# Kernel tuning notes

Hardware: AMD Instinct MI355X
Metric: run time of the kernel (lower is better)

## Reference

```python
"""Two layers of a hybrid diffusion / flow-matching backbone over latent tokens.

Inputs:
  x      (BATCH, SEQ, D_MODEL)     noisy latent tokens, flattened grid (row = t // GRID_W, col = t % GRID_W)
  c      (BATCH, D_MODEL)          per-sample conditioning vector (timestep + pooled condition)
  ctx    (BATCH, CTX_LEN, D_MODEL) context tokens, an un-noised prefix through the same trunk weights
  c_ctx  (D_MODEL,)                learned constant conditioning vector for context tokens
  + per-layer parameters stacked along a leading DEPTH axis.
Output:
  (BATCH, SEQ, D_MODEL) latent stream after the final RMSNorm.

Each layer: adaLN-modulated RMSNorm -> one combined input projection whose columns feed three
parallel token mixers (2-D Fourier mixing, 2-D neighbourhood attention with context keys,
chunked spatial-gating MLP) plus per-channel merge gates -> per-branch projections to D_MODEL,
sigmoid-gated sum, one output projection -> gated residual; then adaLN-modulated RMSNorm ->
gated MLP with a centred depthwise convolution -> gated residual.
"""
import jax, jax.numpy as jnp
from jax import lax
import numpy as np

D_MODEL = 2048
BATCH = 4
SEQ = 4096
DEPTH = 2

GRID_W = 64
CTX_LEN = 256
HEAD_DIM = 128
F_GROUPS = 4
F_W = F_GROUPS * HEAD_DIM
NA_HEADS = 8
NA_W = NA_HEADS * HEAD_DIM
NA_KH = 8
NA_KW = 16
C_GROUPS = 4
C_W = C_GROUPS * HEAD_DIM
CHUNK = 128
D_FF = 5632
CONV_W = 3
EPS = 1e-6
NEG_INF = -1e30

OFF_F = 0
OFF_Q = OFF_F + F_W
OFF_K = OFF_Q + NA_W
OFF_V = OFF_K + NA_W
OFF_C = OFF_V + NA_W
OFF_GATE = OFF_C + 2 * C_W
IN_W = OFF_GATE + 3 * D_MODEL


def rms_norm(x, w):
    x32 = x.astype(jnp.float32)
    y = x32 * lax.rsqrt(jnp.mean(x32 * x32, axis=-1, keepdims=True) + EPS)
    return (y * w.astype(jnp.float32)).astype(x.dtype)


def modulate(h, shift, scale):
    return h * (1 + scale) + shift


def split_proj(p):
    return (p[..., OFF_F:OFF_Q], p[..., OFF_Q:OFF_K], p[..., OFF_K:OFF_V],
            p[..., OFF_V:OFF_C], p[..., OFF_C:OFF_GATE], p[..., OFF_GATE:])


def fourier_mix(xf):
    b, n, _ = xf.shape
    xg = xf.astype(jnp.float32).reshape(b, n, F_GROUPS, HEAD_DIM)
    y = jnp.fft.fftn(xg, axes=(1, 3), norm="ortho").real
    return y.reshape(b, n, F_W).astype(xf.dtype)


def spatial_gating(z, norm_w, ws, bs):
    b, n, _ = z.shape
    z = jax.nn.gelu(z, approximate=False)
    u, v = jnp.split(z, 2, axis=-1)
    v32 = v.astype(jnp.float32).reshape(b, n, C_GROUPS, HEAD_DIM)
    v32 = (v32 - v32.mean(-1, keepdims=True)) * lax.rsqrt(v32.var(-1, keepdims=True) + EPS)
    vn = (v32.reshape(b, n, C_W) * norm_w.astype(jnp.float32)).astype(z.dtype)
    vc = vn.reshape(b, n // CHUNK, CHUNK, C_GROUPS, HEAD_DIM)
    sp = jnp.einsum('gij,bcjgd->bcigd', ws, vc) + bs.T[:, :, None]
    return u * sp.reshape(b, n, C_W)


def depthwise_conv(x, w, bias):
    n = x.shape[1]
    pad = CONV_W // 2
    xp = jnp.pad(x, ((0, 0), (pad, pad), (0, 0)))
    y = bias
    for tap in range(CONV_W):
        y = y + xp[:, tap:tap + n] * w[tap]
    return y


def conv_ffn(h, w_up, conv_w, conv_b, w_down):
    a, gv = jnp.split(h @ w_up, 2, axis=-1)
    a = depthwise_conv(a, conv_w, conv_b)
    return (jax.nn.silu(a) * gv) @ w_down


def context_attention(q, k, v):
    b, l, _ = q.shape
    qh = q.reshape(b, l, NA_HEADS, HEAD_DIM)
    kh = k.reshape(b, l, NA_HEADS, HEAD_DIM)
    vh = v.reshape(b, l, NA_HEADS, HEAD_DIM)
    s = jnp.einsum('bqhd,bkhd->bhqk', qh, kh, preferred_element_type=jnp.float32) * (HEAD_DIM ** -0.5)
    p = jax.nn.softmax(s, axis=-1).astype(v.dtype)
    return jnp.einsum('bhqk,bkhd->bqhd', p, vh).reshape(b, l, NA_W)


def neighborhood_attention(q, k, v, k_ctx, v_ctx, rpb):
    b, s, _ = q.shape
    rows = s // GRID_W
    kh = min(NA_KH, rows)
    scale = HEAD_DIM ** -0.5
    qg = q.reshape(b, rows, GRID_W, NA_HEADS, HEAD_DIM)
    kg = k.reshape(b, rows, GRID_W, NA_HEADS, HEAD_DIM)
    vg = v.reshape(b, rows, GRID_W, NA_HEADS, HEAD_DIM)
    kc = k_ctx.reshape(b, -1, NA_HEADS, HEAD_DIM)
    vc = v_ctx.reshape(b, -1, NA_HEADS, HEAD_DIM)
    cols = np.arange(GRID_W)
    c_start = np.clip(cols - NA_KW // 2, 0, GRID_W - NA_KW)
    col_in = (cols[None, :] >= c_start[:, None]) & (cols[None, :] < c_start[:, None] + NA_KW)
    dc_idx = np.clip(cols[None, :] - cols[:, None] + NA_KW - 1, 0, 2 * NA_KW - 2)

    def row_block(r):
        r_start = jnp.clip(r - kh // 2, 0, rows - kh)
        k_blk = lax.dynamic_slice_in_dim(kg, r_start, kh, axis=1)
        v_blk = lax.dynamic_slice_in_dim(vg, r_start, kh, axis=1)
        q_row = lax.dynamic_index_in_dim(qg, r, axis=1, keepdims=False)
        s_win = jnp.einsum('bqhd,bkwhd->bhqkw', q_row, k_blk,
                           preferred_element_type=jnp.float32) * scale
        dr_idx = r_start + jnp.arange(kh) - r + NA_KH - 1
        bias = rpb[:, dr_idx[None, :, None], dc_idx[:, None, :]]
        s_win = jnp.where(col_in[:, None, :], s_win + bias.astype(jnp.float32), NEG_INF)
        s_ctx = jnp.einsum('bqhd,blhd->bhql', q_row, kc,
                           preferred_element_type=jnp.float32) * scale
        scores = jnp.concatenate([s_win.reshape(b, NA_HEADS, GRID_W, kh * GRID_W), s_ctx], axis=-1)
        p = jax.nn.softmax(scores, axis=-1).astype(v.dtype)
        p_win = p[..., :kh * GRID_W].reshape(b, NA_HEADS, GRID_W, kh, GRID_W)
        p_ctx = p[..., kh * GRID_W:]
        return (jnp.einsum('bhqkw,bkwhd->bqhd', p_win, v_blk)
                + jnp.einsum('bhql,blhd->bqhd', p_ctx, vc))

    out = lax.map(row_block, jnp.arange(rows))
    return jnp.moveaxis(out, 0, 1).reshape(b, s, NA_W)


def gated_merge(f, att, z, gates, norm_w, ws, bs, w_f_out, w_na_out, w_c_out, w_o):
    a_f = fourier_mix(f) @ w_f_out
    a_na = att @ w_na_out
    a_c = spatial_gating(z, norm_w, ws, bs) @ w_c_out
    g_f, g_na, g_c = jnp.split(jax.nn.sigmoid(gates), 3, axis=-1)
    return (g_f * a_f + g_na * a_na + g_c * a_c) @ w_o


def setup_inputs(seed: int = 0) -> dict:
    key = jax.random.key(seed)
    ks = jax.random.split(key, 24)
    f32 = jnp.float32
    nrm = lambda k, shape, s: jax.random.normal(k, shape, f32) * s
    d = D_MODEL
    return {
        "x": nrm(ks[0], (BATCH, SEQ, d), 1.0),
        "c": nrm(ks[1], (BATCH, d), 1.0),
        "ctx": nrm(ks[2], (BATCH, CTX_LEN, d), 1.0),
        "c_ctx": nrm(ks[3], (d,), 1.0),
        "ada_w": nrm(ks[4], (DEPTH, d, 6 * d), 0.5 * d ** -0.5),
        "ada_b": nrm(ks[5], (DEPTH, 6 * d), 0.01),
        "norm1_w": 1.0 + nrm(ks[6], (DEPTH, d), 0.02),
        "norm2_w": 1.0 + nrm(ks[7], (DEPTH, d), 0.02),
        "w_in": nrm(ks[8], (DEPTH, d, IN_W), d ** -0.5),
        "na_rpb": nrm(ks[9], (DEPTH, NA_HEADS, 2 * NA_KH - 1, 2 * NA_KW - 1), 0.1),
        "gmlp_norm_w": 1.0 + nrm(ks[10], (DEPTH, C_W), 0.02),
        "gmlp_ws": nrm(ks[11], (DEPTH, C_GROUPS, CHUNK, CHUNK), CHUNK ** -0.5),
        "gmlp_bs": 1.0 + nrm(ks[12], (DEPTH, C_GROUPS, CHUNK), 0.02),
        "w_f_out": nrm(ks[13], (DEPTH, F_W, d), F_W ** -0.5),
        "w_na_out": nrm(ks[14], (DEPTH, NA_W, d), NA_W ** -0.5),
        "w_c_out": nrm(ks[15], (DEPTH, C_W, d), C_W ** -0.5),
        "w_o": nrm(ks[16], (DEPTH, d, d), d ** -0.5),
        "ffn_up": nrm(ks[17], (DEPTH, d, 2 * D_FF), d ** -0.5),
        "ffn_conv_w": nrm(ks[18], (DEPTH, CONV_W, D_FF), CONV_W ** -0.5),
        "ffn_conv_b": nrm(ks[19], (DEPTH, D_FF), 0.01),
        "ffn_down": nrm(ks[20], (DEPTH, D_FF, d), D_FF ** -0.5),
        "final_norm_w": 1.0 + nrm(ks[21], (d,), 0.02),
    }


def reference(x, c, ctx, c_ctx, ada_w, ada_b, norm1_w, norm2_w, w_in, na_rpb, gmlp_norm_w,
              gmlp_ws, gmlp_bs, w_f_out, w_na_out, w_c_out, w_o, ffn_up, ffn_conv_w, ffn_conv_b,
              ffn_down, final_norm_w):
    xc = ctx
    silu_c = jax.nn.silu(c)
    silu_cc = jax.nn.silu(c_ctx)
    for l in range(DEPTH):
        last = l == DEPTH - 1
        mod_lat = (silu_c @ ada_w[l] + ada_b[l])[:, None, :]
        mod_ctx = silu_cc @ ada_w[l] + ada_b[l]
        sh1, sc1, g1, sh2, sc2, g2 = jnp.split(mod_lat, 6, axis=-1)
        csh1, csc1, cg1, csh2, csc2, cg2 = jnp.split(mod_ctx, 6, axis=-1)
        mix_w = (gmlp_norm_w[l], gmlp_ws[l], gmlp_bs[l], w_f_out[l], w_na_out[l], w_c_out[l], w_o[l])
        ffn_w = (ffn_up[l], ffn_conv_w[l], ffn_conv_b[l], ffn_down[l])

        hc = modulate(rms_norm(xc, norm1_w[l]), csh1, csc1)
        if last:
            k_ctx, v_ctx = jnp.split(hc @ w_in[l][:, OFF_K:OFF_C], 2, axis=-1)
        else:
            f_c, q_c, k_ctx, v_ctx, z_c, gate_c = split_proj(hc @ w_in[l])
            att_c = context_attention(q_c, k_ctx, v_ctx)
            xc = xc + cg1 * gated_merge(f_c, att_c, z_c, gate_c, *mix_w)
            hc2 = modulate(rms_norm(xc, norm2_w[l]), csh2, csc2)
            xc = xc + cg2 * conv_ffn(hc2, *ffn_w)

        h = modulate(rms_norm(x, norm1_w[l]), sh1, sc1)
        f, q, k, v, z, gate = split_proj(h @ w_in[l])
        att = neighborhood_attention(q, k, v, k_ctx, v_ctx, na_rpb[l])
        x = x + g1 * gated_merge(f, att, z, gate, *mix_w)
        h2 = modulate(rms_norm(x, norm2_w[l]), sh2, sc2)
        x = x + g2 * conv_ffn(h2, *ffn_w)
    return rms_norm(x, final_norm_w)
```

## Files before the change

kernel.hip:

```cpp
#include <hip/hip_runtime.h>
#include <hip/hip_cooperative_groups.h>
#include <cstdio>
#include <cstdint>
namespace cg = cooperative_groups;

#define LAS __attribute__((address_space(3)))
typedef unsigned short bf16_t;
typedef short bf16x8 __attribute__((ext_vector_type(8)));
typedef float f32x4 __attribute__((ext_vector_type(4)));
typedef float f32x2 __attribute__((ext_vector_type(2)));
typedef unsigned u32x4 __attribute__((ext_vector_type(4)));
typedef unsigned u32x2 __attribute__((ext_vector_type(2)));

constexpr int DM = 2048, MLAT = 16384, MT = 17408;
constexpr int INW = 10752, DFF = 5632, UPW = 11264;
constexpr int OFF_Q = 512, OFF_K = 1536, OFF_V = 2560, OFF_C = 3584, OFF_G = 4608;
constexpr float EPS = 1e-6f;
constexpr size_t MiB = 1u << 20;
constexpr size_t WS_CTL = 0;
constexpr size_t CTL_ZERO_BYTES = 1 * MiB;
constexpr size_t WS_MODS = 4096;
constexpr size_t WS_BAR = 512 * 1024;
constexpr size_t WS_DFTD = 1 * MiB;
constexpr size_t WS_XC = 2 * MiB;
// ... 312 lines not shown
    __device__ __forceinline__ void operator()(AccRef acc, const Unit& u, int wr, int wc) const {
        if (wr != 0) return;
        const int ln_ = fresh_lane(), fr = ln_ & 15, fq = ln_ >> 4;
#pragma unroll
        for (int ai = 0; ai < 2; ++ai)
#pragma unroll
            for (int m = 0; m < 4; ++m) { const int k2 = m * 16 + fr;
#pragma unroll
                for (int bj = 0; bj < 2; ++bj) { const int bc = u.pn * 4 + 2 * bj + (wc >> 1), n1 = 32 * (wc & 1) + 8 * fq;
                    const f32x4 v0 = acc[ai][bj][m][0], v1 = acc[ai][bj][m][1];
                    u32x4 w; w.x = cvt_pk_bf16(v0[0], v0[1]); w.y = cvt_pk_bf16(v0[2], v0[3]); w.z = cvt_pk_bf16(v1[0], v1[1]); w.w = cvt_pk_bf16(v1[2], v1[3]);
                    *(u32x4*)(zb + ((size_t)k2 * 2048 + bc) * 128 + ai * 64 + n1) = w; } }
    }
};
struct EpiFB {
    static constexpr bool PERM = true, CHAIN = false;
    bf16_t* proj;
    __device__ __forceinline__ void operator()(AccRef acc, const Unit& u, int wr, int wc) const {
        if (wr != 0) return;
        const int ln_ = fresh_lane(), fr = ln_ & 15, fq = ln_ >> 4;
        const float sc = 0.0013810679320049757f; const int k2 = u.aux;
#pragma unroll
        for (int m = 0; m < 4; ++m) { const int k = 64 * (m * 16 + fr) + k2;
#pragma unroll
            for (int bj = 0; bj < 2; ++bj) { const int ncol = u.pn * 256 + 128 * bj + 32 * wc + 8 * fq; const int b = ncol >> 9, ch = ncol & 511;
                const f32x4 v0 = acc[0][bj][m][0] * sc, v1 = acc[0][bj][m][1] * sc;
                u32x4 w; w.x = cvt_pk_bf16(v0[0], v0[1]); w.y = cvt_pk_bf16(v0[2], v0[3]); w.z = cvt_pk_bf16(v1[0], v1[1]); w.w = cvt_pk_bf16(v1[2], v1[3]);
                *(u32x4*)(proj + (size_t)(b * 4096 + k) * INW + ch) = w; } }
    }
};
struct EpiF2 {
    static constexpr bool PERM = true, CHAIN = false;
    bf16_t* proj;
    __device__ __forceinline__ void operator()(AccRef acc, const Unit& u, int wr, int wc) const {
        const int ln_ = fresh_lane(), fr = ln_ & 15, fq = ln_ >> 4;
        const int aux = u.aux; const bool isc = aux >= 4; const int rowbase = isc ? MLAT + (aux - 4) * 256 : aux * 4096;
        const float sc = isc ? 0.005524271728019903f : 0.0013810679320049757f;
        const int row0 = rowbase + u.pm * 256 + wr * 64 + fr, col0 = u.pn * 256 + wc * 32 + 8 * fq;
#pragma unroll
        for (int ai = 0; ai < 2; ++ai)
#pragma unroll
            for (int m = 0; m < 4; ++m) { bf16_t* rowp = proj + (size_t)(row0 + ai * 128 + m * 16) * INW + col0;
#pragma unroll
                for (int bj = 0; bj < 2; ++bj) { const f32x4 v0 = acc[ai][bj][m][0] * sc, v1 = acc[ai][bj][m][1] * sc;
                    u32x4 w; w.x = cvt_pk_bf16(v0[0], v0[1]); w.y = cvt_pk_bf16(v0[2], v0[3]); w.z = cvt_pk_bf16(v1[0], v1[1]); w.w = cvt_pk_bf16(v1[2], v1[3]);
                    *(u32x4*)(rowp + bj * 128) = w; } }
    }
};
typedef f32x4 (&AccMut)[2][2][4][2];
struct EpiBranch {
    static constexpr bool PERM = false, CHAIN = true;
    const bf16_t* proj; bf16_t* merged;
    __device__ __forceinline__ void operator()(AccMut acc, const Unit& u, int wr, int wc) const {
        const int ln_ = fresh_lane(), fr = ln_ & 15, fq = ln_ >> 4;
        const int br = u.aux; const int col0 = u.pn * 256 + wc * 32 + 4 * fq;
#pragma unroll
        for (int ai = 0; ai < 2; ++ai)
#pragma unroll
            for (int m = 0; m < 4; ++m) { const size_t row = (size_t)(u.pm * 256 + ai * 128 + wr * 64 + m * 16 + fr);
#pragma unroll
                for (int bj = 0; bj < 2; ++bj)
#pragma unroll
                    for (int n = 0; n < 2; ++n) { const int col = col0 + bj * 128 + n * 16;
                        const bf16_t* gp = proj + row * INW + OFF_G + br * DM + col;
                        const u32x2 gw = *(const u32x2*)gp; const f32x4 g = (f32x4){bflo(gw.x), bfhi(gw.x), bflo(gw.y), bfhi(gw.y)};
                        if (br < 2) { const u32x2 hw = *(const u32x2*)(gp + DM);
                            const f32x4 r = (f32x4){__builtin_amdgcn_rcpf(fmaxf(bflo(hw.x), 1e-30f)), __builtin_amdgcn_rcpf(fmaxf(bfhi(hw.x), 1e-30f)), __builtin_amdgcn_rcpf(fmaxf(bflo(hw.y), 1e-30f)), __builtin_amdgcn_rcpf(fmaxf(bfhi(hw.y), 1e-30f))};
                            acc[ai][bj][m][n] = acc[ai][bj][m][n] * (g * r); }
                        else { const f32x4 v = acc[ai][bj][m][n] * g; u32x2 w; w.x = cvt_pk_bf16(v[0], v[1]); w.y = cvt_pk_bf16(v[2], v[3]); *(u32x2*)(merged + row * DM + col) = w; } } }
    }
};
struct EpiResid {
    static constexpr bool PERM = false, CHAIN = false;
    const float* src_lat; const float* src_ctx; float* dst_lat; float* dst_ctx; const float* gate;
    __device__ __forceinline__ void operator()(AccRef acc, const Unit& u, int wr, int wc) const {
        const int ln_ = fresh_lane(), fr = ln_ & 15, fq = ln_ >> 4;
        const int pm = u.pm; const int b = pm < 64 ? (pm >> 4) : 4; const float* g = gate + (size_t)b * 12288; const int col0 = u.pn * 256 + wc * 32 + 4 * fq;
        const float* s0 = pm < 64 ? src_lat + (size_t)pm * 256 * DM : src_ctx + (size_t)(pm - 64) * 256 * DM;
        float* d0 = pm < 64 ? dst_lat + (size_t)pm * 256 * DM : dst_ctx + (size_t)(pm - 64) * 256 * DM;
        f32x4 gv[2][2];
#pragma unroll
        for (int bj = 0; bj < 2; ++bj)
#pragma unroll
            for (int n = 0; n < 2; ++n) gv[bj][n] = *(const f32x4*)(g + col0 + bj * 128 + n * 16);
#pragma unroll
        for (int ai = 0; ai < 2; ++ai)
#pragma unroll
            for (int m = 0; m < 4; ++m) { const size_t ro = (size_t)(ai * 128 + wr * 64 + m * 16 + fr) * DM;
#pragma unroll
                for (int bj = 0; bj < 2; ++bj)
#pragma unroll
                    for (int n = 0; n < 2; ++n) { const int col = col0 + bj * 128 + n * 16;
                        if (u.aux) { const f32x4 v = gv[bj][n] * acc[ai][bj][m][n]; float* d = d0 + ro + col;
                            unsafeAtomicAdd(d, v[0]); unsafeAtomicAdd(d + 1, v[1]); unsafeAtomicAdd(d + 2, v[2]); unsafeAtomicAdd(d + 3, v[3]); }
                        else *(f32x4*)(d0 + ro + col) = *(const f32x4*)(s0 + ro + col) + gv[bj][n] * acc[ai][bj][m][n]; } }
    }
};

struct Args { const float* in[22]; float* out; unsigned char* ws; int ph_lo, ph_hi; };

__device__ __forceinline__ void transpose_item(const float* W, int N, bf16_t* WT, int ldk, int koff, LAS float* scr, int item, int lane) {
    const int nblk = N / 32, kb = item / nblk, nb = item % nblk, k0 = 64 * kb, n0 = 32 * nb;
#pragma unroll 8
    for (int i = 0; i < 32; ++i) { const int kk = 2 * i + (lane >> 5); scr[kk * 33 + (lane & 31)] = W[(size_t)(k0 + kk) * N + n0 + (lane & 31)]; }
    LDS_WAIT(); asm volatile("" ::: "memory");
    const int c = lane & 7;
#pragma unroll
    for (int j = 0; j < 4; ++j) { const int n = (lane >> 3) + 8 * j; const LAS float* s = scr + (8 * c) * 33 + n;
        u32x4 o; o.x = cvt_pk_bf16(s[0 * 33], s[1 * 33]); o.y = cvt_pk_bf16(s[2 * 33], s[3 * 33]); o.z = cvt_pk_bf16(s[4 * 33], s[5 * 33]); o.w = cvt_pk_bf16(s[6 * 33], s[7 * 33]);
        *(u32x4*)(WT + (size_t)(n0 + n) * ldk + koff + k0 + 8 * c) = o; }
    LDS_WAIT(); asm volatile("" ::: "memory");
}
template <class AR>
__device__ __forceinline__ void convert_weights(const AR& a, int l, LAS float* scr, int gw, int NGW, int lane) {
    unsigned char* ws = a.ws;
    const float* w_in = a.in[8] + (size_t)l * DM * INW; const float* w_f = a.in[13] + (size_t)l * 512 * DM; const float* w_na = a.in[14] + (size_t)l * 1024 * DM;
    const float* w_c = a.in[15] + (size_t)l * 512 * DM; const float* w_o = a.in[16] + (size_t)l * DM * DM; const float* w_up = a.in[17] + (size_t)l * DM * UPW; const float* w_dn = a.in[20] + (size_t)l * DFF * DM;
    constexpr int I_IN = 32 * 336, I_F = 8 * 64, I_NA = 16 * 64, I_C = 8 * 64, I_O = 32 * 64, I_UP = 32 * 352, I_DN = 88 * 64;
    constexpr int NITEMS = I_IN + I_F + I_NA + I_C + I_O + I_UP + I_DN;
    for (int it = gw; it < NITEMS; it += NGW) {
        int r = it;
        if (r < I_IN) { transpose_item(w_in, INW, (bf16_t*)(ws + WS_WIN), DM, 0, scr, r, lane); continue; } r -= I_IN;
        if (r < I_F) { transpose_item(w_f, DM, (bf16_t*)(ws + WS_WBR), DM, 0, scr, r, lane); continue; } r -= I_F;
        if (r < I_NA) { transpose_item(w_na, DM, (bf16_t*)(ws + WS_WBR), DM, 512, scr, r, lane); continue; } r -= I_NA;
        if (r < I_C) { transpose_item(w_c, DM, (bf16_t*)(ws + WS_WBR), DM, 1536, scr, r, lane); continue; } r -= I_C;
        if (r < I_O) { transpose_item(w_o, DM, (bf16_t*)(ws + WS_WO), DM, 0, scr, r, lane); continue; } r -= I_O;
        if (r < I_UP) { transpose_item(w_up, UPW, (bf16_t*)(ws + WS_WUP), DM, 0, scr, r, lane); continue; } r -= I_UP;
        transpose_item(w_dn, DM, (bf16_t*)(ws + WS_WDN), DFF, 0, scr, r, lane);
    }
}
__device__ __forceinline__ void dft_tables(unsigned char* ws, const LAS float* lut, int gw, int NGW, int lane) {
    bf16_t* tt = (bf16_t*)(ws + WS_TT); bf16_t* ma = (bf16_t*)(ws + WS_MA); bf16_t* dftc = (bf16_t*)(ws + WS_DFTC);
    const int half = lane >> 5, x0 = (lane & 31) * 2;
    for (int it = gw; it < 16384 + 256 + 256; it += NGW) {
        if (it < 16384) { const int k2 = it >> 8, k1 = it & 255; float v0 = 0.f, v1 = 0.f;
            if (k1 < 64) { const int k = 64 * k1 + k2, sh = half ? 3072 : 0;
                v0 = lut[(x0 * k + sh) & 4095]; v1 = lut[((x0 + 1) * k + sh) & 4095]; }
            *(unsigned*)(tt + (size_t)it * 128 + half * 64 + x0) = cvt_pk_bf16(v0, v1);
        } else if (it < 16384 + 256) { const int r = it - 16384; float v0 = 0.f, v1 = 0.f;
            if ((r & 64) == 0) { const int k2 = r & 63, im = r >> 7;
                const int sh = im ? (half ? 2048 : 1024) : (half ? 1024 : 0);
                v0 = lut[(((x0 * k2) & 63) * 64 + sh) & 4095]; v1 = lut[((((x0 + 1) * k2) & 63) * 64 + sh) & 4095]; }
            *(unsigned*)(ma + (size_t)r * 128 + half * 64 + x0) = cvt_pk_bf16(v0, v1);
        } else { const int k = it - 16384 - 256; const int n0 = lane * 8; const int nn = n0 & 255, sh = n0 >= 256 ? 1024 : 0; float v[8];
#pragma unroll
            for (int e = 0; e < 8; ++e) v[e] = lut[((((k * (nn + e)) & 255) * 16) + sh) & 4095];
            u32x4 w; w.x = cvt_pk_bf16(v[0], v[1]); w.y = cvt_pk_bf16(v[2], v[3]); w.z = cvt_pk_bf16(v[4], v[5]); w.w = cvt_pk_bf16(v[6], v[7]);
            *(u32x4*)(dftc + (size_t)k * 8192 + n0) = w; }
    }
}
template <class AR>
__device__ __forceinline__ void mods_items(const AR& a, int gw, int NGW, int lane) {
    float* mods = (float*)(a.ws + WS_MODS);
    for (int it = gw; it < 768; it += NGW) {
        const int l = it / 384, rem = it % 384, cch = rem >> 3, kp = rem & 7; const int col = cch * 256 + lane * 4, k0 = kp * 256;
        float sv[5][4];
#pragma unroll
        for (int r = 0; r < 5; ++r)
#pragma unroll
            for (int i = 0; i < 4; ++i) { const int k = k0 + lane + 64 * i; const float cv = r < 4 ? a.in[1][r * DM + k] : a.in[3][k]; sv[r][i] = fsilu(cv); }
        f32x4 acc[5];
#pragma unroll
        for (int r = 0; r < 5; ++r) acc[r] = (f32x4){0.f, 0.f, 0.f, 0.f};
        const float* wbase = a.in[4] + ((size_t)l * DM + k0) * 12288 + col;
#pragma unroll
        for (int i = 0; i < 4; ++i) {
#pragma unroll 8
            for (int ll = 0; ll < 64; ++ll) { const f32x4 w = *(const f32x4*)(wbase + (size_t)(i * 64 + ll) * 12288);
#pragma unroll
                for (int r = 0; r < 5; ++r) { const float s = __int_as_float(__builtin_amdgcn_readlane(__float_as_int(sv[r][i]), ll)); acc[r] += w * s; } }
        }
        if (kp == 0) { const f32x4 bv = *(const f32x4*)(a.in[5] + (size_t)l * 12288 + col);
#pragma unroll
            for (int r = 0; r < 5; ++r) acc[r] += bv; }
#pragma unroll
        for (int r = 0; r < 5; ++r) { float* d = mods + ((size_t)l * 5 + r) * 12288 + col; unsafeAtomicAdd(d, acc[r][0]); unsafeAtomicAdd(d + 1, acc[r][1]); unsafeAtomicAdd(d + 2, acc[r][2]); unsafeAtomicAdd(d + 3, acc[r][3]); }
    }
}
__device__ __forceinline__ void norm_rows(const float* xlat, const float* xctx, const float* w, const float* mods_l, int shoff, int scoff, bf16_t* XN, int nrows, int gw, int NGW, int lane) {
    for (int row = gw; row < nrows; row += NGW) {
        const float* xr = row < MLAT ? xlat + (size_t)row * DM : xctx + (size_t)(row - MLAT) * DM; const int b = row < MLAT ? (row >> 12) : 4;
        const float* sh = mods_l + (size_t)b * 12288 + shoff; const float* sc = mods_l + (size_t)b * 12288 + scoff;
        f32x4 v[8]; float ss = 0.f;
#pragma unroll
        for (int j = 0; j < 8; ++j) { v[j] = *(const f32x4*)(xr + 4 * lane + 256 * j); ss += (v[j][0] * v[j][0] + v[j][1] * v[j][1]) + (v[j][2] * v[j][2] + v[j][3] * v[j][3]); }
        const float rstd = rsqrtf(wave_sum(ss, lane) * (1.0f / DM) + EPS);
#pragma unroll
        for (int j = 0; j < 8; ++j) { const int col = 4 * lane + 256 * j; const f32x4 wv = *(const f32x4*)(w + col), scv = *(const f32x4*)(sc + col), shv = *(const f32x4*)(sh + col);
            const f32x4 o = (v[j] * rstd * wv) * (scv + 1.0f) + shv; u32x2 pk; pk.x = cvt_pk_bf16(o[0], o[1]); pk.y = cvt_pk_bf16(o[2], o[3]);
            *(u32x2*)(XN + (size_t)row * DM + col) = pk; }
    }
}
__device__ __forceinline__ void final_norm(float* x, const float* w, int gw, int NGW, int lane) {
    for (int row = gw; row < MLAT; row += NGW) { float* xr = x + (size_t)row * DM; f32x4 v[8]; float ss = 0.f;
#pragma unroll
        for (int j = 0; j < 8; ++j) { v[j] = *(const f32x4*)(xr + 4 * lane + 256 * j); ss += (v[j][0] * v[j][0] + v[j][1] * v[j][1]) + (v[j][2] * v[j][2] + v[j][3] * v[j][3]); }
        const float rstd = rsqrtf(wave_sum(ss, lane) * (1.0f / DM) + EPS);
#pragma unroll
        for (int j = 0; j < 8; ++j) { const int col = 4 * lane + 256 * j; *(f32x4*)(xr + col) = v[j] * rstd * *(const f32x4*)(w + col); } }
}
__device__ __forceinline__ void sgu_unit(bf16_t* proj, int row0, int g, const float* nw, const float* wsg, const float* bsg, LAS unsigned char* lds, int tid) {
    LAS bf16_t* vnt = (LAS bf16_t*)lds;
    const int lane = tid & 63, wid = tid >> 6, fr = lane & 15, fq = lane >> 4;
    {
        const int j = tid >> 2, q = tid & 3; const bf16_t* src = proj + (size_t)(row0 + j) * INW + OFF_C + 512 + g * 128 + q * 32;
        float v[32];
#pragma unroll
        for (int i = 0; i < 4; ++i) { const u32x4 w = *(const u32x4*)(src + 8 * i);
            v[8 * i + 0] = bflo(w.x); v[8 * i + 1] = bfhi(w.x); v[8 * i + 2] = bflo(w.y); v[8 * i + 3] = bfhi(w.y); v[8 * i + 4] = bflo(w.z); v[8 * i + 5] = bfhi(w.z); v[8 * i + 6] = bflo(w.w); v[8 * i + 7] = bfhi(w.w); }
        float s = 0.f;
#pragma unroll
        for (int e = 0; e < 32; ++e) s += v[e];
        s += shx(s, 1, lane); s += shx(s, 2, lane); const float mean = s * (1.0f / 128.0f);
        float qv = 0.f;
#pragma unroll
        for (int e = 0; e < 32; ++e) { v[e] -= mean; qv += v[e] * v[e]; }
        qv += shx(qv, 1, lane); qv += shx(qv, 2, lane); const float rstd = rsqrtf(qv * (1.0f / 128.0f) + EPS);
#pragma unroll
        for (int e = 0; e < 32; e += 2) { const int d = q * 32 + e; const unsigned w = cvt_pk_bf16(v[e] * rstd * nw[g * 128 + d], v[e + 1] * rstd * nw[g * 128 + d + 1]);
            vnt[d * 136 + j] = (bf16_t)(w & 0xffffu); vnt[(d + 1) * 136 + j] = (bf16_t)(w >> 16); }
    }
    __syncthreads();
    {
        const int i = 16 * wid + fr;
        bf16x8 wf[4];
#pragma unroll
        for (int ks = 0; ks < 4; ++ks) { const float* wp = wsg + (size_t)i * 128 + 32 * ks + 8 * fq; const f32x4 a = *(const f32x4*)wp, b = *(const f32x4*)(wp + 4);
            u32x4 w; w.x = cvt_pk_bf16(a[0], a[1]); w.y = cvt_pk_bf16(a[2], a[3]); w.z = cvt_pk_bf16(b[0], b[1]); w.w = cvt_pk_bf16(b[2], b[3]); wf[ks] = __builtin_bit_cast(bf16x8, w); }
        const float bias = bsg[i];
        bf16_t* up = proj + (size_t)(row0 + i) * INW + OFF_C + g * 128 + 4 * fq;
#pragma unroll
        for (int nt = 0; nt < 8; ++nt) { f32x4 acc = (f32x4){0.f, 0.f, 0.f, 0.f};
#pragma unroll
            for (int ks = 0; ks < 4; ++ks) { const bf16x8 af = *(const LAS bf16x8*)((const LAS unsigned char*)vnt + (16 * nt + fr) * 272 + (32 * ks + 8 * fq) * 2);
                acc = __builtin_amdgcn_mfma_f32_16x16x32_bf16(af, wf[ks], acc, 0, 0, 0); }
            const u32x2 uw = *(const u32x2*)(up + 16 * nt); u32x2 o;
            o.x = cvt_pk_bf16(bflo(uw.x) * (acc[0] + bias), bfhi(uw.x) * (acc[1] + bias)); o.y = cvt_pk_bf16(bflo(uw.y) * (acc[2] + bias), bfhi(uw.y) * (acc[3] + bias));
            *(u32x2*)(up + 16 * nt) = o; }
    }
    __syncthreads();
}
template <bool LAT>
__device__ __forceinline__ void attn_task(bf16_t* proj, const bf16_t* vt, const bf16_t* vtc, const float* rpb, int t, int lane) {
    constexpr int NCH = LAT ? 16 : 8, WCH = LAT ? 8 : 0;
    const int fr = lane & 15, fq = lane >> 4;
    int b, h, r = 0, cgp = 0, qrow;
    if (LAT) { cgp = t & 3; r = (t >> 2) & 63; h = (t >> 8) & 7; b = t >> 11; qrow = b * 4096 + r * 64 + cgp * 16 + fr; }
    else { const int qg = t & 15; h = (t >> 4) & 7; b = t >> 7; qrow = MLAT + b * 256 + qg * 16 + fr; }
    bf16_t* qp = proj + (size_t)qrow * INW + OFF_Q + h * 128;
    bf16x8 qf[4];
#pragma unroll
    for (int ks = 0; ks < 4; ++ks) qf[ks] = *(const bf16x8*)(qp + ks * 32 + fq * 8);
    const int rs = r < 4 ? 0 : (r > 60 ? 56 : r - 4);
    const int cb = cgp == 0 ? 0 : (cgp == 1 ? 8 : (cgp == 2 ? 24 : 32));
    float S[NCH][8];
    const int kap = 8 * (fr >> 2) + (fr & 3);
    const bf16_t* kbase = proj + OFF_K + h * 128 + fq * 8;
    bf16x8 kf[2][8];
#define ATT_LOADK(buf, c) do { _Pragma("unroll") for (int tt = 0; tt < 2; ++tt) { \
        const int krow = ((c) < WCH) ? (b * 4096 + (rs + (c)) * 64 + cb + kap + 4 * tt) : (MLAT + b * 256 + 32 * ((c) - WCH) + kap + 4 * tt); \
        const bf16_t* kp = kbase + (size_t)krow * INW; \
        _Pragma("unroll") for (int ks = 0; ks < 4; ++ks) kf[buf][tt * 4 + ks] = *(const bf16x8*)(kp + ks * 32); } } while (0)
    ATT_LOADK(0, 0);
#pragma unroll
    for (int c = 0; c < NCH; ++c) {
        if (c + 1 < NCH) ATT_LOADK((c + 1) & 1, c + 1);
        __builtin_amdgcn_sched_barrier(0);
#pragma unroll
        for (int tt = 0; tt < 2; ++tt) {
            f32x4 acc = (f32x4){0.f, 0.f, 0.f, 0.f};
#pragma unroll
            for (int ks = 0; ks < 4; ++ks) acc = __builtin_amdgcn_mfma_f32_16x16x32_bf16(kf[c & 1][tt * 4 + ks], qf[ks], acc, 0, 0, 0);
            S[c][4 * tt + 0] = acc[0]; S[c][4 * tt + 1] = acc[1]; S[c][4 * tt + 2] = acc[2]; S[c][4 * tt + 3] = acc[3];
        }
        __builtin_amdgcn_sched_barrier(0);
    }
#undef ATT_LOADK
    if (LAT) {
        const int qc = cgp * 16 + fr; const int cs = qc < 8 ? 0 : (qc > 56 ? 48 : qc - 8);
#pragma unroll
        for (int c = 0; c < WCH; ++c) { const int dr = rs + c - r + 7; const float* rp = rpb + (h * 15 + dr) * 31;
#pragma unroll
            for (int jj = 0; jj < 8; ++jj) { const int kc = cb + 8 * fq + jj; const bool valid = (kc >= cs) && (kc < cs + 16); int dc = kc - qc + 15; dc = dc < 0 ? 0 : (dc > 30 ? 30 : dc);
                const float bias = rp[dc]; S[c][jj] = valid ? S[c][jj] + bias : -1e30f; } }
    }
    float mx = -3.0e38f;
#pragma unroll
    for (int c = 0; c < NCH; ++c)
#pragma unroll
        for (int jj = 0; jj < 8; ++jj) mx = fmaxf(mx, S[c][jj]);
    mx = fmaxf(mx, shx(mx, 16, lane)); mx = fmaxf(mx, shx(mx, 32, lane));
    float sum = 0.f; bf16x8 pf[NCH];
#pragma unroll
    for (int c = 0; c < NCH; ++c) { float p[8];
#pragma unroll
        for (int jj = 0; jj < 8; ++jj) { p[jj] = __builtin_amdgcn_exp2f((S[c][jj] - mx) * 1.44269504089f); sum += p[jj]; }
        u32x4 w; w.x = cvt_pk_bf16(p[0], p[1]); w.y = cvt_pk_bf16(p[2], p[3]); w.z = cvt_pk_bf16(p[4], p[5]); w.w = cvt_pk_bf16(p[6], p[7]); pf[c] = __builtin_bit_cast(bf16x8, w); }
    sum += shx(sum, 16, lane); sum += shx(sum, 32, lane);
    const float inv = 1.0f / sum;
    const bf16_t* vlat = vt + ((size_t)(b * 1024 + h * 128 + fr)) * 4096 + cb + 8 * fq;
    const bf16_t* vctx = vtc + ((size_t)(b * 1024 + h * 128 + fr)) * 256 + 8 * fq;
    constexpr int NBH = NCH / 8, NQ = 8 * NBH;
    bf16x8 vf[2][8];
#define ATT_LOADV(buf, q) do { const int dt_ = (q) / NBH, hb_ = (q) % NBH; _Pragma("unroll") for (int i = 0; i < 8; ++i) { const int c_ = hb_ * 8 + i; \
        const bf16_t* vp = (c_ < WCH) ? (vlat + (size_t)dt_ * 16 * 4096 + (rs + c_) * 64) : (vctx + (size_t)dt_ * 16 * 256 + 32 * (c_ - WCH)); \
        vf[buf][i] = *(const bf16x8*)vp; } } while (0)
    ATT_LOADV(0, 0);
    f32x4 oacc = (f32x4){0.f, 0.f, 0.f, 0.f};
#pragma unroll
    for (int q = 0; q < NQ; ++q) {
        if (q + 1 < NQ) ATT_LOADV((q + 1) & 1, q + 1);
        __builtin_amdgcn_sched_barrier(0);
        const int dt = q / NBH, hb = q % NBH;
        if (hb == 0) oacc = (f32x4){0.f, 0.f, 0.f, 0.f};
#pragma unroll
        for (int i = 0; i < 8; ++i) oacc = __builtin_amdgcn_mfma_f32_16x16x32_bf16(vf[q & 1][i], pf[hb * 8 + i], oacc, 0, 0, 0);
        if (hb == NBH - 1) { u32x2 o; o.x = cvt_pk_bf16(oacc[0] * inv, oacc[1] * inv); o.y = cvt_pk_bf16(oacc[2] * inv, oacc[3] * inv);
            *(u32x2*)(qp + dt * 16 + 4 * fq) = o; }
        __builtin_amdgcn_sched_barrier(0);
    }
#undef ATT_LOADV
}
__device__ __forceinline__ void conv_items(const bf16_t* up, bf16_t* hmid, const float* cw, const float* cbias, int nrows, int gtid, int NT) {
    const int nitems = (nrows / 16) * 704;
    for (int it = gtid; it < nitems; it += NT) {
        const int cg8 = it % 704, rb = it / 704; const int row0 = rb * 16, ch = cg8 * 8;
        const int seqlen = row0 < MLAT ? 4096 : 256; const int ts = (row0 < MLAT ? row0 : row0 - MLAT) & (seqlen - 1);
        float w0[8], w1[8], w2[8], bb[8];
#pragma unroll
        for (int e = 0; e < 8; ++e) { w0[e] = cw[ch + e]; w1[e] = cw[DFF + ch + e]; w2[e] = cw[2 * DFF + ch + e]; bb[e] = cbias[ch + e]; }
        const bf16_t* ap = up + (size_t)row0 * UPW + ch; const bf16_t* gp = ap + DFF; bf16_t* hp = hmid + (size_t)row0 * DFF + ch;
        u32x4 prev = (u32x4){0u, 0u, 0u, 0u}; if (ts > 0) prev = *(const u32x4*)(ap - UPW);
        u32x4 cur = *(const u32x4*)ap;
        for (int i = 0; i < 16; ++i) {
            u32x4 nxt = (u32x4){0u, 0u, 0u, 0u}; if (i < 15 || ts + 16 < seqlen) nxt = *(const u32x4*)(ap + (size_t)(i + 1) * UPW);
            const u32x4 gw = *(const u32x4*)(gp + (size_t)i * UPW);
            float o[8];
#pragma unroll
            for (int e = 0; e < 4; ++e) {
                const float y0 = bb[2 * e] + w0[2 * e] * bflo(prev[e]) + w1[2 * e] * bflo(cur[e]) + w2[2 * e] * bflo(nxt[e]);
                const float y1 = bb[2 * e + 1] + w0[2 * e + 1] * bfhi(prev[e]) + w1[2 * e + 1] * bfhi(cur[e]) + w2[2 * e + 1] * bfhi(nxt[e]);
                o[2 * e] = fsilu(y0) * bflo(gw[e]); o[2 * e + 1] = fsilu(y1) * bfhi(gw[e]); }
            u32x4 w; w.x = cvt_pk_bf16(o[0], o[1]); w.y = cvt_pk_bf16(o[2], o[3]); w.z = cvt_pk_bf16(o[4], o[5]); w.w = cvt_pk_bf16(o[6], o[7]);
            *(u32x4*)(hp + (size_t)i * DFF) = w;
            prev = cur; cur = nxt;
        }
    }
}


#define XB_TMO      128
#define XB_XCNT(j)  (256  + 64 * (j))
#define XB_XSUB(j)  (1280 + 64 * (j))
#define XB_XGEN(j)  (2304 + 64 * (j))
#define XB_TOP      3328
#define XB_TOPGEN   3392
#define XCD_BAR_WORDS 3456
#define XB_SPIN_CAP (1u << 18)
__device__ __forceinline__ unsigned xb_ld(unsigned* p)              { return __hip_atomic_load(p, __ATOMIC_RELAXED, __HIP_MEMORY_SCOPE_AGENT); }
__device__ __forceinline__ unsigned xb_add(unsigned* p, unsigned v) { return __hip_atomic_fetch_add(p, v, __ATOMIC_RELAXED, __HIP_MEMORY_SCOPE_AGENT); }
__device__ __forceinline__ unsigned xb_xcc_id() { return (unsigned)__builtin_amdgcn_s_getreg((3 << 11) | 20) & 0xFu; }
#define XB_SPIN(cond, bar) do { unsigned _sp = 0; while (cond) { __builtin_amdgcn_s_sleep(1); \
    if ((++_sp & 255u) == 0u) { if (xb_ld(&(bar)[XB_TMO])) break; if (_sp > XB_SPIN_CAP) { atomicAdd(&(bar)[XB_TMO], 1u); break; } } } } while (0)
struct XcdBarrier { unsigned* bar; unsigned x; volatile LAS unsigned* st; };
__device__ __forceinline__ XcdBarrier xcd_barrier_post(unsigned* bar, volatile LAS unsigned* st) {
    XcdBarrier b; b.bar = bar; b.x = xb_xcc_id(); b.st = st;
    if (threadIdx.x == 0) (void)xb_add(&bar[XB_XCNT(b.x)], 1u);
    return b;
}
__device__ __forceinline__ void xcd_barrier_complete(unsigned* bar, unsigned x, unsigned& nloc, unsigned& nx) {
    const unsigned G = gridDim.x * gridDim.y * gridDim.z;
    unsigned sum, cnt, mine, sp = 0u;
    for (;;) {
        sum = 0u; cnt = 0u; mine = 0u;
#pragma unroll
        for (unsigned j = 0; j < 16; ++j) { const unsigned c = xb_ld(&bar[XB_XCNT(j)]); sum += c; cnt += (c > 0u) ? 1u : 0u; mine = (j == x) ? c : mine; }
        if (sum == G) break;
        __builtin_amdgcn_s_sleep(1);
        if ((++sp & 255u) == 0u) { if (xb_ld(&bar[XB_TMO])) break; if (sp > XB_SPIN_CAP) { atomicAdd(&bar[XB_TMO], 1u); break; } }
    }
    nloc = mine > 0u ? mine : 1u; nx = cnt > 0u ? cnt : 1u;
}
__device__ __forceinline__ void xcd_barrier(const XcdBarrier& b) {
    asm volatile("s_waitcnt vmcnt(0)" ::: "memory");
    __syncthreads();
    if (threadIdx.x == 0) {
        unsigned* bar = b.bar;
        __builtin_amdgcn_s_waitcnt(0);
        unsigned nloc = b.st[0], nx = b.st[1];
        if (nloc == 0u) { xcd_barrier_complete(bar, b.x, nloc, nx); b.st[0] = nloc; b.st[1] = nx; }
        const unsigned old = xb_add(&bar[XB_XSUB(b.x)], 1u);
        const unsigned gen = old / nloc;
        if (old + 1u == (gen + 1u) * nloc) {
            __builtin_amdgcn_fence(__ATOMIC_RELEASE, "agent");
            asm volatile("s_waitcnt vmcnt(0)" ::: "memory");
            const unsigned og = xb_add(&bar[XB_TOP], 1u);
            const unsigned tg = og / nx;
            if (og + 1u == (tg + 1u) * nx) xb_add(&bar[XB_TOPGEN], 1u);
            else XB_SPIN(xb_ld(&bar[XB_TOPGEN]) == tg, bar);
            __builtin_amdgcn_fence(__ATOMIC_ACQUIRE, "agent");
            xb_add(&bar[XB_XGEN(b.x)], 1u);
            asm volatile("s_waitcnt vmcnt(0)" ::: "memory");
        } else {
            XB_SPIN(xb_ld(&bar[XB_XGEN(b.x)]) == gen, bar);
            __builtin_amdgcn_fence(__ATOMIC_ACQUIRE, "agent");
            asm volatile("s_waitcnt vmcnt(0)" ::: "memory");
        }
    }
    __syncthreads();
}
constexpr int NPHASE = 24;
__global__ void __launch_bounds__(512, 2) mega(Args a_) {
    extern __shared__ __attribute__((aligned(16))) unsigned char lds_raw[];
    LAS unsigned char* lds = (LAS unsigned char*)lds_raw;
    cg::grid_group grid = cg::this_grid();
    const int G = gridDim.x, cu = blockIdx.x, NGW = G * 8, wave = __builtin_amdgcn_readfirstlane((int)threadIdx.x >> 6);

    volatile LAS unsigned* xst = (volatile LAS unsigned*)(lds + 143360);
    if (threadIdx.x < 4) xst[threadIdx.x] = 0u;
    __syncthreads();
    const XcdBarrier xbar = xcd_barrier_post((unsigned*)(a_.ws + WS_BAR), xst);

    const int ph_lo = a_.ph_lo, ph_hi = a_.ph_hi;
    for (int p = ph_lo; p < ph_hi; ++p) {
        if (p > ph_lo) { if (p == 1) grid.sync(); else xcd_barrier(xbar); }
#define PH_IDS const int lane = fresh_lane(); const int tid = wave * 64 + lane, gw = cu * 8 + wave; (void)tid; (void)gw; (void)lane;
        typedef const __attribute__((address_space(4))) Args KArgs;
        KArgs* ap = (KArgs*)__builtin_amdgcn_kernarg_segment_ptr(); asm volatile("" : "+s"(ap));
        KArgs& a = *ap;
        unsigned char* ws = a.ws;
        unsigned* ctl = (unsigned*)(ws + WS_CTL);
        bf16_t* PROJ = (bf16_t*)(ws + WS_BIG); bf16_t* XN = (bf16_t*)(ws + WS_XN); bf16_t* HMID = (bf16_t*)(ws + WS_HMID);
        float* XC = (float*)(ws + WS_XC); float* mods = (float*)(ws + WS_MODS);
        bf16_t* VT = (bf16_t*)(ws + WS_VT); bf16_t* VTC = (bf16_t*)(ws + WS_VTC);
        if (p == 0) { PH_IDS
            LAS float* lut = (LAS float*)(lds + 72 * 1024);
            for (int i = tid; i < 4096; i += 512) lut[i] = cospif((float)i * (1.0f / 2048.0f));
            __syncthreads();
            if (cu == 0) { bf16_t* dd = (bf16_t*)(ws + WS_DFTD);
                for (int e = tid; e < 256 * 128; e += 512) { const int row = e >> 7, d = e & 127, j = row & 127; const float ang = (float)((j * d) & 127) * (1.0f / 64.0f);
                    const float v = row < 128 ? cospif(ang) : sinpif(ang); dd[e] = (bf16_t)(cvt_pk_bf16(v, 0.f) & 0xffffu); } }
            for (int i = cu * 512 + tid; i < 1024 * DM / 4; i += G * 512) ((f32x4*)XC)[i] = ((const f32x4*)a.in[2])[i];
            mods_items(a, gw, NGW, lane);
            convert_weights(a, 0, (LAS float*)(lds + wave * 8704), gw, NGW, lane);
            dft_tables(ws, lut, gw, NGW, lane);
            continue;
        }
        if (p == NPHASE - 1) { PH_IDS final_norm(a.out, a.in[21], gw, NGW, lane); continue; }
        const int l = (p - 1) / 11, s = (p - 1) % 11;
        const float* mods_l = mods + (size_t)l * 5 * 12288;
        const float* xlat = (l == 0) ? a.in[0] : a.out; const float* xctx = (l == 0) ? a.in[2] : XC;
        const int nMall = (l == 0) ? 68 : 64;
        switch (s) {
        case 0: { PH_IDS
            if (l == 1) { LAS float* lut = (LAS float*)(lds + 72 * 1024);
                for (int i = tid; i < 4096; i += 512) lut[i] = cospif((float)i * (1.0f / 2048.0f));
                __syncthreads();
                convert_weights(a, 1, (LAS float*)(lds + wave * 8704), gw, NGW, lane);
                dft_tables(ws, lut, gw, NGW, lane); }
            norm_rows(xlat, xctx, a.in[6] + (size_t)l * DM, mods_l, 0, 2048, XN, MT, gw, NGW, lane);
        } break;
        case 1: { PH_IDS
            SchedGrid S; S.so.init(nMall, 42, G, cu); S.A = (const char*)XN; S.B = (const char*)(ws + WS_WIN); S.tsA = (size_t)256 * DM * 2; S.tsB = (size_t)256 * DM * 2; S.nt = 32;
            S.nextra = (l == 0) ? 0 : 32; S.ex_pm0 = 64; S.ex_pn0 = 6; S.ex_w = 8; S.ex_ks = 1;
            EpiInProj E{PROJ, VT, VTC};
            pg8::gemm_phase<EpiInProj, SchedGrid>(lds, tid, DM, DM, S, E);
        } break;
        case 2: { PH_IDS
            const int nun = 512 + ((l == 0) ? 32 : 0);
            for (int u = cu; u < nun; u += G) { int row0, g;
                if (u < 512) { const int b = u >> 7, ch = (u >> 2) & 31; g = u & 3; row0 = b * 4096 + ch * 128; }
                else { const int e = u - 512; const int b = e >> 3, ch = (e >> 2) & 1; g = e & 3; row0 = MLAT + b * 256 + ch * 128; }
                sgu_unit(PROJ, row0, g, a.in[10] + (size_t)l * 512, a.in[11] + ((size_t)l * 4 + g) * 128 * 128, a.in[12] + ((size_t)l * 4 + g) * 128, lds, tid); }
            __syncthreads();
            { SchedF1L S{(const char*)(ws + WS_DFTD), (const char*)PROJ, G, cu}; EpiF1L E{(bf16_t*)(ws + WS_U)};
              pg8::gemm_phase<EpiF1L, SchedF1L>(lds, wave * 64 + fresh_lane(), 128, INW, S, E); }
            if (l == 0) { SchedF1 S{(const char*)(ws + WS_DFTD), (const char*)PROJ, G, (cu + 128) % G, 16}; EpiF1 E{nullptr, (bf16_t*)(ws + WS_PQTC)};
              pg8::gemm_phase<EpiF1, SchedF1>(lds, wave * 64 + fresh_lane(), 128, INW, S, E); }
        } break;
        case 3: { PH_IDS
            { SchedFA S{(const char*)(ws + WS_MA), (const char*)(ws + WS_U), G, cu}; EpiFA E{(bf16_t*)(ws + WS_ZBUF)};
              pg8::gemm_phase<EpiFA, SchedFA>(lds, tid, 128, 128, S, E); }
            if (l == 0) { SchedF2 S{(const char*)(ws + WS_DFTC), (const char*)(ws + WS_PQTC), G, (cu + 128) % G, 8}; EpiF2 E{PROJ};
              pg8::gemm_phase<EpiF2, SchedF2>(lds, wave * 64 + fresh_lane(), 8192, 8192, S, E); }
            const int lane2 = fresh_lane();
            const int ntask = 8192 + ((l == 0) ? 512 : 0), lim = ntask / 2; unsigned* cnt = ctl + 64 * l; const float* rpb = a.in[9] + (size_t)l * 8 * 15 * 31;
            for (;;) { int t = 0; if (lane2 == 0) t = (int)atomicAdd(cnt, 1u); t = __builtin_amdgcn_readfirstlane(t); if (t >= lim) break;
                if (t < 8192) attn_task<true>(PROJ, VT, VTC, rpb, t, lane2); else attn_task<false>(PROJ, VT, VTC, rpb, t - 8192, lane2); }
        } break;
        case 4: { PH_IDS
            { SchedFB S{(const char*)(ws + WS_TT), (const char*)(ws + WS_ZBUF), G, cu}; EpiFB E{PROJ};
              pg8::gemm_phase<EpiFB, SchedFB>(lds, tid, 128, 128, S, E); }
            const int lane2 = fresh_lane();
            const int ntask = 8192 + ((l == 0) ? 512 : 0), lim = ntask / 2; unsigned* cnt = ctl + 64 * l + 16; const float* rpb = a.in[9] + (size_t)l * 8 * 15 * 31;
            for (;;) { int t = 0; if (lane2 == 0) t = (int)atomicAdd(cnt, 1u); t = __builtin_amdgcn_readfirstlane(t) + lim; if (t >= ntask) break;
                if (t < 8192) attn_task<true>(PROJ, VT, VTC, rpb, t, lane2); else attn_task<false>(PROJ, VT, VTC, rpb, t - 8192, lane2); }
        } break;
        case 5: { PH_IDS
            SchedBranch S; S.so.init(nMall, 8, G, cu); S.proj = (const char*)PROJ; S.wbr = (const char*)(ws + WS_WBR);
            EpiBranch E{PROJ, XN};
            pg8::gemm_phase<EpiBranch, SchedBranch>(lds, tid, INW, DM, S, E);
        } break;
        case 6: { PH_IDS
            SchedGrid S; S.so.init(64, 8, G, cu); S.A = (const char*)XN; S.B = (const char*)(ws + WS_WO); S.tsA = (size_t)256 * DM * 2; S.tsB = (size_t)256 * DM * 2; S.nt = 32;
            S.nextra = (l == 0) ? 32 * 8 : 0; S.ex_pm0 = 64; S.ex_pn0 = 0; S.ex_w = 8; S.ex_ks = 8;
            EpiResid E{xlat, XC, a.out, XC, mods_l + 4096};
            pg8::gemm_phase<EpiResid, SchedGrid>(lds, tid, DM, DM, S, E);
        } break;
        case 7: { PH_IDS
            norm_rows(a.out, XC, a.in[7] + (size_t)l * DM, mods_l, 6144, 8192, XN, nMall * 256, gw, NGW, lane);
        } break;
        case 8: { PH_IDS
            SchedGrid S; S.so.init(nMall, 44, G, cu); S.A = (const char*)XN; S.B = (const char*)(ws + WS_WUP); S.tsA = (size_t)256 * DM * 2; S.tsB = (size_t)256 * DM * 2; S.nt = 32; S.nextra = 0; S.ex_pm0 = 0; S.ex_pn0 = 0; S.ex_w = 1; S.ex_ks = 1;
            EpiPlain E{PROJ, UPW};
            pg8::gemm_phase<EpiPlain, SchedGrid>(lds, tid, DM, DM, S, E);
        } break;
        case 9: { PH_IDS
            conv_items(PROJ, HMID, a.in[18] + (size_t)l * 3 * DFF, a.in[19] + (size_t)l * DFF, nMall * 256, cu * 512 + tid, G * 512);
        } break;
        case 10: { PH_IDS
            SchedGrid S; S.so.init(64, 8, G, cu); S.A = (const char*)HMID; S.B = (const char*)(ws + WS_WDN); S.tsA = (size_t)256 * DFF * 2; S.tsB = (size_t)256 * DFF * 2; S.nt = 88;
            S.nextra = (l == 0) ? 32 * 4 : 0; S.ex_pm0 = 64; S.ex_pn0 = 0; S.ex_w = 8; S.ex_ks = 4;
            EpiResid E{a.out, XC, a.out, XC, mods_l + 10240};
            pg8::gemm_phase<EpiResid, SchedGrid>(lds, tid, DFF, DFF, S, E);
        } break;
        }
    }
}

extern "C" void kernel_launch(void* const* d_in, const int* in_sizes, int n_in, void* d_out, int out_size, void* d_ws, size_t ws_size, hipStream_t stream) {
    static int grid = 0;
    if (grid == 0) {
        if (n_in != 22 || ws_size < WS_END) { fprintf(stderr, "kernel_launch: unexpected n_in %d / ws_size %zu (need %zu)\n", n_in, ws_size, (size_t)WS_END); grid = -1; return; }
        int dev = 0, cus = 0, per_cu = 0;
        hipGetDevice(&dev); hipDeviceGetAttribute(&cus, hipDeviceAttributeMultiprocessorCount, dev);
        if (hipFuncSetAttribute((const void*)mega, hipFuncAttributeMaxDynamicSharedMemorySize, LDS_BYTES) != hipSuccess) { fprintf(stderr, "kernel_launch: hipFuncSetAttribute failed\n"); grid = -1; return; }
        hipOccupancyMaxActiveBlocksPerMultiprocessor(&per_cu, (const void*)mega, 512, LDS_BYTES);
        (void)hipGetLastError();
        if (per_cu < 1) fprintf(stderr, "kernel_launch: occupancy query says %d blocks/CU\n", per_cu);
        grid = cus > 0 ? cus : 256;
    }
    if (grid < 0) return;
    hipMemsetAsync((char*)d_ws + WS_CTL, 0, CTL_ZERO_BYTES, stream);
    Args a{};
    for (int i = 0; i < 22; ++i) a.in[i] = (const float*)d_in[i];
    a.out = (float*)d_out; a.ws = (unsigned char*)d_ws; a.ph_lo = 0; a.ph_hi = NPHASE;
    void* args[] = {&a};
    hipError_t e = hipLaunchCooperativeKernel((const void*)mega, dim3(grid), dim3(512), args, LDS_BYTES, stream);
    if (e != hipSuccess) fprintf(stderr, "kernel_launch: cooperative launch failed: %s (grid %d)\n", hipGetErrorString(e), grid);
}
```

Before: 6.060 ms.

## Stage context K/V in LDS per block and statically assign attention tiles

Attention work changes from a dynamic atomic-counter task queue to a static assignment. Each workgroup handles one (batch, head, row-block) and first copies that head's 256 context keys and transposed context values into swizzled LDS, so every wave reads context K/V from shared memory instead of global. The aim is to cut repeated global traffic for context keys and values and to remove atomic contention. In exchange it adds two block barriers and loses dynamic load balancing. Separately, the modulation GEMV is split into twice as many smaller K-chunks with deeper unrolling to expose more parallelism, at the cost of more atomic adds.

Result: faster. 5.734 ms (-5.4%).

```diff
diff --git a/kernel.hip b/kernel.hip
--- a/kernel.hip
+++ b/kernel.hip
@@ -488,20 +488,20 @@
 template <class AR>
 __device__ __forceinline__ void mods_items(const AR& a, int gw, int NGW, int lane) {
     float* mods = (float*)(a.ws + WS_MODS);
-    for (int it = gw; it < 768; it += NGW) {
-        const int l = it / 384, rem = it % 384, cch = rem >> 3, kp = rem & 7; const int col = cch * 256 + lane * 4, k0 = kp * 256;
-        float sv[5][4];
+    for (int it = gw; it < 1536; it += NGW) {
+        const int l = it / 768, rem = it % 768, cch = rem >> 4, kp = rem & 15; const int col = cch * 256 + lane * 4, k0 = kp * 128;
+        float sv[5][2];
 #pragma unroll
         for (int r = 0; r < 5; ++r)
 #pragma unroll
-            for (int i = 0; i < 4; ++i) { const int k = k0 + lane + 64 * i; const float cv = r < 4 ? a.in[1][r * DM + k] : a.in[3][k]; sv[r][i] = fsilu(cv); }
+            for (int i = 0; i < 2; ++i) { const int k = k0 + lane + 64 * i; const float cv = r < 4 ? a.in[1][r * DM + k] : a.in[3][k]; sv[r][i] = fsilu(cv); }
         f32x4 acc[5];
 #pragma unroll
         for (int r = 0; r < 5; ++r) acc[r] = (f32x4){0.f, 0.f, 0.f, 0.f};
         const float* wbase = a.in[4] + ((size_t)l * DM + k0) * 12288 + col;
 #pragma unroll
-        for (int i = 0; i < 4; ++i) {
-#pragma unroll 8
+        for (int i = 0; i < 2; ++i) {
+#pragma unroll 16
             for (int ll = 0; ll < 64; ++ll) { const f32x4 w = *(const f32x4*)(wbase + (size_t)(i * 64 + ll) * 12288);
 #pragma unroll
                 for (int r = 0; r < 5; ++r) { const float s = __int_as_float(__builtin_amdgcn_readlane(__float_as_int(sv[r][i]), ll)); acc[r] += w * s; } }
@@ -577,7 +577,7 @@
     __syncthreads();
 }
 template <bool LAT>
-__device__ __forceinline__ void attn_task(bf16_t* proj, const bf16_t* vt, const bf16_t* vtc, const float* rpb, int t, int lane) {
+__device__ __forceinline__ void attn_task(bf16_t* proj, const bf16_t* vt, const float* rpb, int t, int lane, const LAS unsigned char* cl) {
     constexpr int NCH = LAT ? 16 : 8, WCH = LAT ? 8 : 0;
     const int fr = lane & 15, fq = lane >> 4;
     int b, h, r = 0, cgp = 0, qrow;
@@ -594,9 +594,10 @@
     const bf16_t* kbase = proj + OFF_K + h * 128 + fq * 8;
     bf16x8 kf[2][8];
 #define ATT_LOADK(buf, c) do { _Pragma("unroll") for (int tt = 0; tt < 2; ++tt) { \
-        const int krow = ((c) < WCH) ? (b * 4096 + (rs + (c)) * 64 + cb + kap + 4 * tt) : (MLAT + b * 256 + 32 * ((c) - WCH) + kap + 4 * tt); \
-        const bf16_t* kp = kbase + (size_t)krow * INW; \
-        _Pragma("unroll") for (int ks = 0; ks < 4; ++ks) kf[buf][tt * 4 + ks] = *(const bf16x8*)(kp + ks * 32); } } while (0)
+        if ((c) < WCH) { const int krow = b * 4096 + (rs + (c)) * 64 + cb + kap + 4 * tt; const bf16_t* kp = kbase + (size_t)krow * INW; \
+            _Pragma("unroll") for (int ks = 0; ks < 4; ++ks) kf[buf][tt * 4 + ks] = *(const bf16x8*)(kp + ks * 32); } \
+        else { const LAS unsigned char* kp = cl + (32 * ((c) - WCH) + kap + 4 * tt) * 256; \
+            _Pragma("unroll") for (int ks = 0; ks < 4; ++ks) kf[buf][tt * 4 + ks] = *(const LAS bf16x8*)(kp + (((ks * 4 + fq) ^ fr) * 16)); } } } while (0)
     ATT_LOADK(0, 0);
 #pragma unroll
     for (int c = 0; c < NCH; ++c) {
@@ -635,12 +636,11 @@
     sum += shx(sum, 16, lane); sum += shx(sum, 32, lane);
     const float inv = 1.0f / sum;
     const bf16_t* vlat = vt + ((size_t)(b * 1024 + h * 128 + fr)) * 4096 + cb + 8 * fq;
-    const bf16_t* vctx = vtc + ((size_t)(b * 1024 + h * 128 + fr)) * 256 + 8 * fq;
     constexpr int NBH = NCH / 8, NQ = 8 * NBH;
     bf16x8 vf[2][8];
 #define ATT_LOADV(buf, q) do { const int dt_ = (q) / NBH, hb_ = (q) % NBH; _Pragma("unroll") for (int i = 0; i < 8; ++i) { const int c_ = hb_ * 8 + i; \
-        const bf16_t* vp = (c_ < WCH) ? (vlat + (size_t)dt_ * 16 * 4096 + (rs + c_) * 64) : (vctx + (size_t)dt_ * 16 * 256 + 32 * (c_ - WCH)); \
-        vf[buf][i] = *(const bf16x8*)vp; } } while (0)
+        if (c_ < WCH) vf[buf][i] = *(const bf16x8*)(vlat + (size_t)dt_ * 16 * 4096 + (rs + c_) * 64); \
+        else vf[buf][i] = *(const LAS bf16x8*)(cl + 65536 + (dt_ * 16 + fr) * 512 + ((((c_ - WCH) * 4 + fq) ^ fr) * 16)); } } while (0)
     ATT_LOADV(0, 0);
     f32x4 oacc = (f32x4){0.f, 0.f, 0.f, 0.f};
 #pragma unroll
@@ -656,6 +656,24 @@
         __builtin_amdgcn_sched_barrier(0);
     }
 #undef ATT_LOADV
+}
+__device__ __forceinline__ void attn_block(bf16_t* proj, const bf16_t* vt, const bf16_t* vtc, const float* rpb, int vcu, int half, bool ctxq, LAS unsigned char* lds, int wave) {
+    const int bh = vcu >> 3, b = bh >> 3, h = bh & 7, rb = vcu & 7;
+    __syncthreads();
+    { const int tid = wave * 64 + fresh_lane();
+#pragma unroll
+      for (int i = 0; i < 8; ++i) { const int idx = tid + 512 * i, key = idx >> 4, ch = idx & 15, g = (key & 3) | (((key >> 3) & 3) << 2);
+          const u32x4 v = *(const u32x4*)(proj + (size_t)(MLAT + b * 256 + key) * INW + OFF_K + h * 128 + ch * 8);
+          *(LAS u32x4*)(lds + key * 256 + ((ch ^ g) * 16)) = v; }
+#pragma unroll
+      for (int i = 0; i < 8; ++i) { const int idx = tid + 512 * i, d = idx >> 5, ch = idx & 31;
+          const u32x4 v = *(const u32x4*)(vtc + (size_t)(b * 1024 + h * 128 + d) * 256 + ch * 8);
+          *(LAS u32x4*)(lds + 65536 + d * 512 + ((ch ^ (d & 15)) * 16)) = v; } }
+    __syncthreads();
+    const int lane = fresh_lane();
+    for (int round = 0; round < 2; ++round) { const int r = rb * 8 + half * 4 + round * 2 + (wave >> 2), cgp = wave & 3;
+        attn_task<true>(proj, vt, rpb, ((bh * 64 + r) << 2) + cgp, lane, lds); }
+    if (ctxq && wave == 0) attn_task<false>(proj, vt, rpb, bh * 16 + rb * 2 + half, lane, lds);
 }
 __device__ __forceinline__ void conv_items(const bf16_t* up, bf16_t* hmid, const float* cw, const float* cbias, int nrows, int gtid, int NT) {
     const int nitems = (nrows / 16) * 704;
@@ -819,18 +837,12 @@
               pg8::gemm_phase<EpiFA, SchedFA>(lds, tid, 128, 128, S, E); }
             if (l == 0) { SchedF2 S{(const char*)(ws + WS_DFTC), (const char*)(ws + WS_PQTC), G, (cu + 128) % G, 8}; EpiF2 E{PROJ};
               pg8::gemm_phase<EpiF2, SchedF2>(lds, wave * 64 + fresh_lane(), 8192, 8192, S, E); }
-            const int lane2 = fresh_lane();
-            const int ntask = 8192 + ((l == 0) ? 512 : 0), lim = ntask / 2; unsigned* cnt = ctl + 64 * l; const float* rpb = a.in[9] + (size_t)l * 8 * 15 * 31;
-            for (;;) { int t = 0; if (lane2 == 0) t = (int)atomicAdd(cnt, 1u); t = __builtin_amdgcn_readfirstlane(t); if (t >= lim) break;
-                if (t < 8192) attn_task<true>(PROJ, VT, VTC, rpb, t, lane2); else attn_task<false>(PROJ, VT, VTC, rpb, t - 8192, lane2); }
+            for (int vcu = cu; vcu < 256; vcu += G) attn_block(PROJ, VT, VTC, a.in[9] + (size_t)l * 8 * 15 * 31, vcu, 0, l == 0, lds, wave);
         } break;
         case 4: { PH_IDS
             { SchedFB S{(const char*)(ws + WS_TT), (const char*)(ws + WS_ZBUF), G, cu}; EpiFB E{PROJ};
               pg8::gemm_phase<EpiFB, SchedFB>(lds, tid, 128, 128, S, E); }
-            const int lane2 = fresh_lane();
-            const int ntask = 8192 + ((l == 0) ? 512 : 0), lim = ntask / 2; unsigned* cnt = ctl + 64 * l + 16; const float* rpb = a.in[9] + (size_t)l * 8 * 15 * 31;
-            for (;;) { int t = 0; if (lane2 == 0) t = (int)atomicAdd(cnt, 1u); t = __builtin_amdgcn_readfirstlane(t) + lim; if (t >= ntask) break;
-                if (t < 8192) attn_task<true>(PROJ, VT, VTC, rpb, t, lane2); else attn_task<false>(PROJ, VT, VTC, rpb, t - 8192, lane2); }
+            for (int vcu = cu; vcu < 256; vcu += G) attn_block(PROJ, VT, VTC, a.in[9] + (size_t)l * 8 * 15 * 31, vcu, 1, l == 0, lds, wave);
         } break;
         case 5: { PH_IDS
             SchedBranch S; S.so.init(nMall, 8, G, cu); S.proj = (const char*)PROJ; S.wbr = (const char*)(ws + WS_WBR);
```
